# Optimization experiments

Measured on AMD Instinct MI355X. Metric: run time of the kernel, lower is better.

Reference implementation:

```python
"""One inference step of a 1-layer hybrid streaming encoder (parallel head groups: chunked spatial-gating MLP + differential attention with T5 relative bias), adaLN-conditioned, for two request groups sharing all weights.

Inputs:
  x_prompt (BATCH, SEQ, D_MODEL)      first SEQ frames of BATCH new streams (positions 0..SEQ-1)
  x_sample (DEC_BATCH, DEC_SEQ, D_MODEL) next frames of DEC_BATCH running streams (positions PAST_LEN..)
  cache_k  (DEPTH, DEC_BATCH, PAST_LEN, N_HEADS, 2*HEAD_DIM)  cached keys [k1|k2] per head
  cache_v  (DEPTH, DEC_BATCH, PAST_LEN, N_HEADS, V_HEAD_DIM)  cached values
  c_prompt (BATCH, D_MODEL), c_sample (DEC_BATCH, D_MODEL)    conditioning vectors
  followed by the weights.
Outputs (tuple):
  y_prompt      (BATCH, SEQ, D_MODEL)
  y_sample      (DEC_BATCH, DEC_SEQ, D_MODEL)
  new_k_prompt  (DEPTH, BATCH, SEQ, N_HEADS, 2*HEAD_DIM)
  new_v_prompt  (DEPTH, BATCH, SEQ, N_HEADS, V_HEAD_DIM)
  new_k_sample  (DEPTH, DEC_BATCH, DEC_SEQ, N_HEADS, 2*HEAD_DIM)
  new_v_sample  (DEPTH, DEC_BATCH, DEC_SEQ, N_HEADS, V_HEAD_DIM)
  new_gv_sample (DEPTH, DEC_BATCH, DEC_SEQ, MLP_GROUPS, MLP_GROUP_DIM)  normalised gate rows v of the open 128-chunk
"""
import math
import jax, jax.numpy as jnp
from jax import lax

D_MODEL = 2048
BATCH = 2
SEQ = 16384
DEPTH = 1
DEC_BATCH = 16
DEC_SEQ = 64
PAST_LEN = 2048

CHUNK = 64
MLP_WIDTH = D_MODEL // 2
ATTN_WIDTH = D_MODEL - MLP_WIDTH
MLP_GROUPS = 8
MLP_GROUP_DIM = MLP_WIDTH // MLP_GROUPS
MLP_CHUNK = 128
N_HEADS = 8
HEAD_DIM = ATTN_WIDTH // (2 * N_HEADS)
V_HEAD_DIM = 2 * HEAD_DIM
QK_WIDTH = N_HEADS * 2 * HEAD_DIM
V_WIDTH = N_HEADS * V_HEAD_DIM
IN_WIDTH = 2 * MLP_WIDTH + 2 * QK_WIDTH + V_WIDTH
D_FF = ((8 * D_MODEL // 3 + 255) // 256) * 256
N_BUCKETS = 32
MAX_DISTANCE = 128
Q_BLOCK = 128
EPS = 1e-6


def rmsnorm(x, g):
    xf = x.astype(jnp.float32)
    y = xf * lax.rsqrt(jnp.mean(xf * xf, axis=-1, keepdims=True) + EPS)
    return (y * g.astype(jnp.float32)).astype(x.dtype)


def layernorm(x, g, b):
    xf = x.astype(jnp.float32)
    mu = jnp.mean(xf, axis=-1, keepdims=True)
    var = jnp.mean(jnp.square(xf - mu), axis=-1, keepdims=True)
    y = (xf - mu) * lax.rsqrt(var + EPS)
    return (y * g.astype(jnp.float32) + b.astype(jnp.float32)).astype(x.dtype)


def modulate(h, shift, scale):
    return h * (1 + scale[:, None, :]) + shift[:, None, :]


def adaln(c, w, b, n):
    m = jnp.einsum('bd,de->be', jax.nn.silu(c), w) + b
    return jnp.split(m, n, axis=-1)


def t5_bucket(rel):
    nb = N_BUCKETS // 2
    max_exact = nb // 2
    ret = jnp.where(rel > 0, nb, 0)
    n = jnp.abs(rel)
    nf = jnp.maximum(n, 1).astype(jnp.float32)
    large = max_exact + (jnp.log(nf / max_exact) / math.log(MAX_DISTANCE / max_exact)
                         * (nb - max_exact)).astype(jnp.int32)
    large = jnp.minimum(large, nb - 1)
    return ret + jnp.where(n < max_exact, n, large)


def diff_attention(q, k, v, q_pos, k_pos, lam, rel_bias):
    bias = jnp.transpose(rel_bias[t5_bucket(k_pos[None, :] - q_pos[:, None])], (2, 0, 1)).astype(jnp.float32)
    allowed = (k_pos[None, :] // CHUNK) <= (q_pos[:, None] // CHUNK)
    logits = jnp.einsum('bqhtd,bkhtd->bthqk', q, k).astype(jnp.float32) * (HEAD_DIM ** -0.5) + bias[None, None]
    logits = jnp.where(allowed[None, None, None], logits, -jnp.inf)
    probs = jax.nn.softmax(logits, axis=-1)
    attn = probs[:, 0] - lam * probs[:, 1]
    return jnp.einsum('bhqk,bkhd->bqhd', attn.astype(v.dtype), v)


def prompt_attention(q, k, v, pos, lam, rel_bias):
    B, S = q.shape[:2]
    nb = S // Q_BLOCK
    qb = jnp.swapaxes(q.reshape(B, nb, Q_BLOCK, N_HEADS, 2, HEAD_DIM), 0, 1)
    pb = pos.reshape(nb, Q_BLOCK)
    out = lax.map(lambda a: diff_attention(a[0], k, v, a[1], pos, lam, rel_bias), (qb, pb))
    return jnp.swapaxes(out, 0, 1).reshape(B, S, N_HEADS, V_HEAD_DIM)


def diff_lambda(lq1, lk1, lq2, lk2, lam_init):
    f = jnp.float32
    return (jnp.exp(jnp.sum(lq1.astype(f) * lk1.astype(f))) -
            jnp.exp(jnp.sum(lq2.astype(f) * lk2.astype(f))) + lam_init)


def mixer_in(x, shift, scale, g_norm, w_in, ln_g, ln_b):
    B, S = x.shape[:2]
    h = modulate(rmsnorm(x, g_norm), shift, scale)
    z = jnp.einsum('bsd,de->bse', h, w_in)
    o1 = MLP_WIDTH
    o2 = 2 * MLP_WIDTH
    o3 = o2 + QK_WIDTH
    o4 = o3 + QK_WIDTH
    u = jax.nn.gelu(z[..., :o1])
    gv = layernorm(jax.nn.gelu(z[..., o1:o2]), ln_g, ln_b)
    q = z[..., o2:o3].reshape(B, S, N_HEADS, 2, HEAD_DIM)
    k = z[..., o3:o4].reshape(B, S, N_HEADS, 2, HEAD_DIM)
    v = z[..., o4:].reshape(B, S, N_HEADS, V_HEAD_DIM)
    return u, gv, q, k, v


def spatial_gate(u, gv, w_s, b_s):
    T = u.shape[2]
    idx = jnp.arange(T)
    mask = (idx[None, :] // CHUNK) <= (idx[:, None] // CHUNK)
    w = jnp.where(mask[None], w_s[:, :T, :T], 0)
    mixed = jnp.einsum('gij,bnjgc->bnigc', w, gv) + jnp.transpose(b_s[:, :T])[None, None, :, :, None]
    return u * mixed


def mixer_out(x, m, a, gate, sub_g, lam_init, w_out):
    B, S = x.shape[:2]
    a = rmsnorm(a, sub_g) * (1 - lam_init)
    cat = jnp.concatenate([m.reshape(B, S, MLP_WIDTH), a.reshape(B, S, ATTN_WIDTH)], axis=-1)
    return x + gate[:, None, :] * jnp.einsum('bse,ed->bsd', cat, w_out)


def ffn_sublayer(x, shift, scale, gate, g_norm, w_ffn_in, w_ffn_out):
    h = modulate(rmsnorm(x, g_norm), shift, scale)
    zg, zu = jnp.split(jnp.einsum('bsd,df->bsf', h, w_ffn_in), 2, axis=-1)
    return x + gate[:, None, :] * jnp.einsum('bsf,fd->bsd', jax.nn.silu(zg) * zu, w_ffn_out)


def setup_inputs(seed: int = 0) -> dict:
    key = jax.random.key(seed)
    ks = jax.random.split(key, 32)
    f = jnp.float32
    nrm = lambda k, s, sc: jax.random.normal(k, s, f) * sc
    D = D_MODEL
    return {
        'x_prompt': nrm(ks[0], (BATCH, SEQ, D), 1.0),
        'x_sample': nrm(ks[1], (DEC_BATCH, DEC_SEQ, D), 1.0),
        'cache_k': nrm(ks[2], (DEPTH, DEC_BATCH, PAST_LEN, N_HEADS, 2 * HEAD_DIM), 1.0),
        'cache_v': nrm(ks[3], (DEPTH, DEC_BATCH, PAST_LEN, N_HEADS, V_HEAD_DIM), 1.0),
        'c_prompt': nrm(ks[4], (BATCH, D), 1.0),
        'c_sample': nrm(ks[5], (DEC_BATCH, D), 1.0),
        'rel_bias': nrm(ks[6], (N_BUCKETS, N_HEADS), 0.5),
        'w_ada': nrm(ks[7], (DEPTH, D, 6 * D), 0.5 * D ** -0.5),
        'b_ada': nrm(ks[8], (DEPTH, 6 * D), 0.01),
        'w_ada_final': nrm(ks[9], (D, 2 * D), 0.5 * D ** -0.5),
        'b_ada_final': nrm(ks[10], (2 * D,), 0.01),
        'g_mix': 1.0 + nrm(ks[11], (DEPTH, D), 0.01),
        'g_ffn': 1.0 + nrm(ks[12], (DEPTH, D), 0.01),
        'g_final': 1.0 + nrm(ks[13], (D,), 0.01),
        'w_in': nrm(ks[14], (DEPTH, D, IN_WIDTH), D ** -0.5),
        'mlp_ln_g': 1.0 + nrm(ks[15], (DEPTH, MLP_WIDTH), 0.01),
        'mlp_ln_b': nrm(ks[16], (DEPTH, MLP_WIDTH), 0.01),
        'w_s': nrm(ks[17], (DEPTH, MLP_GROUPS, MLP_CHUNK, MLP_CHUNK), MLP_CHUNK ** -0.5),
        'b_s': 1.0 + nrm(ks[18], (DEPTH, MLP_GROUPS, MLP_CHUNK), 0.01),
        'lambda_q1': nrm(ks[19], (DEPTH, HEAD_DIM), 0.1),
        'lambda_k1': nrm(ks[20], (DEPTH, HEAD_DIM), 0.1),
        'lambda_q2': nrm(ks[21], (DEPTH, HEAD_DIM), 0.1),
        'lambda_k2': nrm(ks[22], (DEPTH, HEAD_DIM), 0.1),
        'sub_g': 1.0 + nrm(ks[23], (DEPTH, V_HEAD_DIM), 0.01),
        'w_out': nrm(ks[24], (DEPTH, D, D), D ** -0.5),
        'w_ffn_in': nrm(ks[25], (DEPTH, D, 2 * D_FF), D ** -0.5),
        'w_ffn_out': nrm(ks[26], (DEPTH, D_FF, D), D_FF ** -0.5),
    }


def reference(x_prompt, x_sample, cache_k, cache_v, c_prompt, c_sample, rel_bias,
              w_ada, b_ada, w_ada_final, b_ada_final, g_mix, g_ffn, g_final,
              w_in, mlp_ln_g, mlp_ln_b, w_s, b_s, lambda_q1, lambda_k1, lambda_q2, lambda_k2,
              sub_g, w_out, w_ffn_in, w_ffn_out):
    B, S, _ = x_prompt.shape
    DB, T, _ = x_sample.shape
    nc = S // MLP_CHUNK
    pos_p = jnp.arange(S, dtype=jnp.int32)
    q_pos_s = PAST_LEN + jnp.arange(T, dtype=jnp.int32)
    k_pos_s = jnp.arange(PAST_LEN + T, dtype=jnp.int32)
    xp, xs = x_prompt, x_sample
    kp_rows, vp_rows, ks_rows, vs_rows, gvs_rows = [], [], [], [], []
    for l in range(DEPTH):
        lam_init = 0.8 - 0.6 * math.exp(-0.3 * l)
        lam = diff_lambda(lambda_q1[l], lambda_k1[l], lambda_q2[l], lambda_k2[l], lam_init)

        sh1, sc1, gt1, sh2, sc2, gt2 = adaln(c_prompt, w_ada[l], b_ada[l], 6)
        u, gv, q, k, v = mixer_in(xp, sh1, sc1, g_mix[l], w_in[l], mlp_ln_g[l], mlp_ln_b[l])
        m = spatial_gate(u.reshape(B, nc, MLP_CHUNK, MLP_GROUPS, MLP_GROUP_DIM),
                         gv.reshape(B, nc, MLP_CHUNK, MLP_GROUPS, MLP_GROUP_DIM), w_s[l], b_s[l])
        a = prompt_attention(q, k, v, pos_p, lam, rel_bias)
        xp = mixer_out(xp, m, a, gt1, sub_g[l], lam_init, w_out[l])
        xp = ffn_sublayer(xp, sh2, sc2, gt2, g_ffn[l], w_ffn_in[l], w_ffn_out[l])
        kp_rows.append(k.reshape(B, S, N_HEADS, 2 * HEAD_DIM))
        vp_rows.append(v)

        sh1, sc1, gt1, sh2, sc2, gt2 = adaln(c_sample, w_ada[l], b_ada[l], 6)
        u, gv, q, k, v = mixer_in(xs, sh1, sc1, g_mix[l], w_in[l], mlp_ln_g[l], mlp_ln_b[l])
        gv_s = gv.reshape(DB, T, MLP_GROUPS, MLP_GROUP_DIM)
        m = spatial_gate(u.reshape(DB, 1, T, MLP_GROUPS, MLP_GROUP_DIM), gv_s[:, None], w_s[l], b_s[l])
        k_all = jnp.concatenate([cache_k[l].reshape(DB, PAST_LEN, N_HEADS, 2, HEAD_DIM), k], axis=1)
        v_all = jnp.concatenate([cache_v[l], v], axis=1)
        a = diff_attention(q, k_all, v_all, q_pos_s, k_pos_s, lam, rel_bias)
        xs = mixer_out(xs, m, a, gt1, sub_g[l], lam_init, w_out[l])
        xs = ffn_sublayer(xs, sh2, sc2, gt2, g_ffn[l], w_ffn_in[l], w_ffn_out[l])
        ks_rows.append(k.reshape(DB, T, N_HEADS, 2 * HEAD_DIM))
        vs_rows.append(v)
        gvs_rows.append(gv_s)

    shp, scp = adaln(c_prompt, w_ada_final, b_ada_final, 2)
    shs, scs = adaln(c_sample, w_ada_final, b_ada_final, 2)
    y_prompt = modulate(rmsnorm(xp, g_final), shp, scp)
    y_sample = modulate(rmsnorm(xs, g_final), shs, scs)
    new_k_prompt = jnp.stack(kp_rows)
    new_v_prompt = jnp.stack(vp_rows)
    new_k_sample = jnp.stack(ks_rows)
    new_v_sample = jnp.stack(vs_rows)
    new_gv_sample = jnp.stack(gvs_rows)
    return (y_prompt, y_sample, new_k_prompt, new_v_prompt, new_k_sample, new_v_sample, new_gv_sample)
```

## Files before the change

### kernel.hip

```cpp
#include <hip/hip_runtime.h>
#include <hip/hip_bf16.h>
#include <hip/hip_cooperative_groups.h>
#include <cstdio>
#include <cstdint>
#include <cmath>
namespace cg = cooperative_groups;
#ifndef PROBE_REP
#define PROBE_REP 0
#endif
__device__ __forceinline__ int opaque_i(int v) { asm volatile("" : "+s"(v)); return v; }
__device__ __forceinline__ int fresh_lane() { int l; asm volatile("v_mbcnt_lo_u32_b32 %0, -1, 0\n\tv_mbcnt_hi_u32_b32 %0, -1, %0" : "=v"(l)); return l; }
namespace pg8 {
#define PG8_LAS __attribute__((address_space(3)))
typedef unsigned short bf16_t;
typedef short bf16x8 __attribute__((ext_vector_type(8)));
typedef float f32x4 __attribute__((ext_vector_type(4)));
typedef unsigned u32x4 __attribute__((ext_vector_type(4)));
constexpr int BM = 256, BK = 64, HALF = 128, HTB = HALF * BK * 2  , STAGE_BYTES = 8 * HTB, NXCD = 8, WGM = 8;

__host__ __device__ __forceinline__ int lds_byte(int r, int c) { const int st = (r >> 4) * 2 + (c >> 5), rr = r & 15, cc = c & 31, ob = rr * 64 + cc * 2; return st * 1024 + (ob ^ (((ob >> 9) & 1) << 5)); }
__host__ __device__ __forceinline__ void stage_rc(int b, int& R, int& C) { const int st = b / 1024, sb = b % 1024, swz = sb ^ (((sb >> 9) & 1) << 5); R = (st >> 1) * 16 + swz / 64; C = (st & 1) * 32 + (swz % 64) / 2; }
__host__ __device__ __forceinline__ int perm32(int rho) { const int n = rho >> 4, i = rho & 15; return 8 * (i >> 2) + 4 * n + (i & 3); }

struct Unit { int pm, pn, k0, nt, split; };
// ... 408 lines not shown
    WAIT_BAR(0);                                              \
    DMA_K(3,0);                                               \
    ROT(); \
    int t=1; \
    for(;t+7<NT;t+=2){ \
      ASTEP(t,false,true,true,true,LATE);     WAIT_BAR(3); ROT(); \
      ASTEP(t+1,false,true,true,true,LATE);   WAIT_BAR(3); ROT(); \
    } \
    for(;t+1<NT;t+=2){ \
      ASTEP(t,false,(t+3<NT),(t+2<NT),(t+1<NT),LATE);       ENDW(t);   ROT(); \
      ASTEP(t+1,false,(t+4<NT),(t+3<NT),(t+2<NT),LATE);     ENDW(t+1); ROT(); \
    } \
    ASTEP(NT-1,false,false,false,false,LATE); \
    if(LATE){ pv4(o,vb0+VOFF(NT-1),__builtin_bit_cast(bf16x8,pw0),__builtin_bit_cast(bf16x8,pw1),__builtin_bit_cast(bf16x8,pw2),__builtin_bit_cast(bf16x8,pw3)); } \
  }while(0)
  if(wid>=4) __builtin_amdgcn_s_setprio(1);
  STEPS(true);
  __builtin_amdgcn_s_setprio(0);
  #undef STEPS
  #undef ASTEP
  #undef PVX
  #undef EX2
  #undef PK
  #undef RD8
  #undef MF
  #undef MX3
  {auto rr=__builtin_amdgcn_permlane32_swap(__float_as_uint(l_reg),__float_as_uint(l_reg),false,false);l_reg=__uint_as_float(rr[0])+__uint_as_float(rr[1]);}
  if(hi==0)wsf[32+r32]=l_reg;
  asm volatile("s_waitcnt vmcnt(0) lgkmcnt(0)\n\ts_barrier":::"memory");
  float rli[16];
  #pragma unroll
  for(int r=0;r<16;++r)rli[r]=__builtin_amdgcn_rcpf(wsf[32+crow(r,hi)]);
  bf16*Ow=O+(rowbase+q0+wid*QBLK)*ODM+h*128;
  { bf16*stg=(bf16*)(shm+wid*8192);
    #pragma unroll
    for(int r=0;r<16;++r){const int orow=crow(r,hi);
      #pragma unroll
      for(int d0=0;d0<4;++d0)stg[orow*128+d0*32+r32]=__float2bfloat16(o[d0][r]*rli[r]);}
    asm volatile("s_waitcnt lgkmcnt(0)":::"memory");
    #pragma unroll
    for(int i=0;i<8;++i){const int row=i*4+(lane>>4),ch=lane&15; const u32x4 v=*(const u32x4*)(stg+row*128+ch*8); ATTN_STORE16(Ow+(long)row*ODM+ch*8,v);} }
  asm volatile("s_waitcnt lgkmcnt(0)\n\ts_barrier":::"memory");
  #undef DMA_K
  #undef DMA_V
  #undef VOFF
  #undef ROT
  #undef ENDW
}
constexpr int ATTN_LDS_BYTES=LDS_BYTES;
#undef SBAR
#undef WAIT_BAR
}
#define LAS __attribute__((address_space(3)))
typedef unsigned short bf16;
typedef unsigned v4u __attribute__((ext_vector_type(4)));
typedef unsigned v2u __attribute__((ext_vector_type(2)));
typedef float f32x4 __attribute__((ext_vector_type(4)));
typedef short bf16x8 __attribute__((ext_vector_type(8)));
typedef float f32x16 __attribute__((ext_vector_type(16)));
#define LDS_WAIT() asm volatile("s_waitcnt lgkmcnt(0)" ::: "memory")
constexpr int NWAVES = 8, NTHR = 512;
constexpr int D = 2048, MROWS = 33792, MP = 32768, NIN = 5120, DFF = 5632;
constexpr float EPS = 1e-6f, LOG2E = 1.4426950408889634f;
constexpr size_t MiB = 1u << 20;
constexpr size_t WS_BAR = 983040, WS_MOD = 0, WS_MODF = 1 * MiB, WS_WIN = 2 * MiB, WS_WOUT = 22 * MiB, WS_WFI = 30 * MiB, WS_WFO = 74 * MiB, WS_H = 96 * MiB, WS_CAT = 228 * MiB,
                 WS_U = 360 * MiB, WS_G = 426 * MiB, WS_Q = 492 * MiB, WS_K = 558 * MiB, WS_V = 624 * MiB, WS_O = 690 * MiB, WS_F = 228 * MiB, WS_X1B = 690 * MiB, WS_X2B = 96 * MiB, WS_PART = 822 * MiB, WS_END = 854 * MiB;
constexpr long OUT_Y = 0, OUT_GVS = 138412032L;
constexpr int LDS_BYTES = 147456, RING_BYTES = 131072, BT_OFF = 126976;
static_assert(attn_body::ATTN_LDS_BYTES <= BT_OFF && BT_OFF + 8 * 196 * 4 <= LDS_BYTES, "LDS map");

__device__ __forceinline__ unsigned f2bf(float f) { unsigned u = __builtin_bit_cast(unsigned, f); return (u + 0x7fffu + ((u >> 16) & 1u)) >> 16; }
typedef float f32x2_pk __attribute__((ext_vector_type(2))); typedef __bf16 bf16x2_pk __attribute__((ext_vector_type(2)));
__device__ __forceinline__ unsigned pk2(float lo, float hi) { f32x2_pk v = {lo, hi}; bf16x2_pk b = __builtin_convertvector(v, bf16x2_pk); return __builtin_bit_cast(unsigned, b); }
__device__ __forceinline__ float bf2f(unsigned short h) { return __builtin_bit_cast(float, (unsigned)h << 16); }
__device__ __forceinline__ float bflo(unsigned w) { return __builtin_bit_cast(float, w << 16); }
__device__ __forceinline__ float bfhi(unsigned w) { return __builtin_bit_cast(float, w & 0xffff0000u); }
__device__ __forceinline__ float wave_sum(float v) {
#pragma unroll
    for (int o = 1; o < 64; o <<= 1) v += __shfl_xor(v, o);
    return v;
}
__device__ __forceinline__ int row_batch(int row) { return row < MP ? (row >> 14) : 2 + ((row - MP) >> 6); }

struct Args { const float* in[27]; float* out; unsigned char* ws; int ph_lo, ph_hi; };
enum { I_XP = 0, I_XS, I_CK, I_CV, I_CP, I_CS, I_RB, I_WADA, I_BADA, I_WADAF, I_BADAF, I_GMIX, I_GFFN, I_GFIN, I_WIN, I_LNG, I_LNB, I_WS, I_BS, I_LQ1, I_LK1, I_LQ2, I_LK2, I_SUBG, I_WOUT, I_WFI, I_WFO };

__device__ __forceinline__ void p0_transpose_item(const float* W, int K, int N, bf16* WT, int mode, LAS float* scr, int item, int lane) {
    const int nblk = N / 64, kb = item / nblk, nb = item % nblk, k0 = 64 * kb, n0 = 64 * nb;
    int rbase = n0;
    if (mode == 1) { const int j = n0 < DFF ? n0 : n0 - DFF; rbase = (j >> 7) * 256 + (n0 < DFF ? 0 : 128) + (j & 127); }
    const float* src = W + (size_t)k0 * N + n0 + lane;
    float wv[64];
#pragma unroll
    for (int i = 0; i < 64; ++i) wv[i] = src[(size_t)i * N];
#pragma unroll
    for (int i = 0; i < 64; ++i) scr[i * 65 + lane] = wv[i];
    LDS_WAIT(); asm volatile("" ::: "memory");
    const int c = lane & 7;
#pragma unroll
    for (int j = 0; j < 8; ++j) { const int n = (lane >> 3) + 8 * j; const LAS float* s = scr + (8 * c) * 65 + n;
        v4u o; o.x = pk2(s[0 * 65], s[1 * 65]); o.y = pk2(s[2 * 65], s[3 * 65]); o.z = pk2(s[4 * 65], s[5 * 65]); o.w = pk2(s[6 * 65], s[7 * 65]);
        *(v4u*)(WT + (size_t)(rbase + n) * K + k0 + 8 * c) = o; }
    LDS_WAIT(); asm volatile("" ::: "memory");
}
__device__ __forceinline__ void adaln_unit(const Args& a, LAS unsigned char* lds, int unit, int tid, int wave, int lane) {
    LAS float* sc = (LAS float*)lds;
    LAS float* red = (LAS float*)(lds + 18 * 1024 * 4);
    const int j0 = unit * 64; const bool fin = j0 >= 12288;
    const float* W = fin ? a.in[I_WADAF] : a.in[I_WADA]; const int N = fin ? 4096 : 12288; const int jc = (fin ? j0 - 12288 : j0) + lane;
    float acc[18];
#pragma unroll
    for (int r = 0; r < 18; ++r) acc[r] = 0.f;
    for (int kh = 0; kh < 2; ++kh) {
        __syncthreads();
        for (int i = tid; i < 18 * 1024; i += NTHR) { const int r = i >> 10, k = (i & 1023) + kh * 1024; const float c = r < 2 ? a.in[I_CP][r * 2048 + k] : a.in[I_CS][(r - 2) * 2048 + k];
            sc[i] = c / (1.0f + __expf(-c)); }
        __syncthreads();
        const int kb = wave * 128;
        for (int k = 0; k < 128; k += 16) {
            float w[16];
#pragma unroll
            for (int e = 0; e < 16; ++e) w[e] = W[(size_t)(kh * 1024 + kb + k + e) * N + jc];
#pragma unroll
            for (int q = 0; q < 4; ++q)
#pragma unroll
                for (int r = 0; r < 18; ++r) { const f32x4 s = *(const LAS f32x4*)(sc + r * 1024 + kb + k + 4 * q); acc[r] += s[0] * w[4 * q] + s[1] * w[4 * q + 1] + s[2] * w[4 * q + 2] + s[3] * w[4 * q + 3]; }
        }
    }
#pragma unroll
    for (int r = 0; r < 18; ++r) red[(wave * 18 + r) * 64 + lane] = acc[r];
    __syncthreads();
    for (int i = tid; i < 18 * 64; i += NTHR) { const int r = i >> 6, l = i & 63; float s = 0.f;
#pragma unroll
        for (int w = 0; w < 8; ++w) s += red[(w * 18 + r) * 64 + l];
        const int j = (fin ? j0 - 12288 : j0) + l;
        if (fin) ((float*)(a.ws + WS_MODF))[r * 4096 + j] = s + a.in[I_BADAF][j]; else ((float*)(a.ws + WS_MOD))[r * 12288 + j] = s + a.in[I_BADA][j]; }
    __syncthreads();
}
__device__ __forceinline__ void p0_prologue(const Args& a, LAS unsigned char* lds, int vcu, int G, int tid, int wave, int lane) {
    for (int rp = 0, nrp = opaque_i(((PROBE_REP >> 12) & 1) ? 2 : 1); rp < nrp; ++rp)
    for (int u = vcu; u < 256; u += G) adaln_unit(a, lds, u, tid, wave, lane);
    LAS float* scr = (LAS float*)(lds + wave * 17408);
    const int gw = vcu * NWAVES + wave, NGW = G * NWAVES;
    constexpr int I_1 = (D / 64) * (NIN / 64), I_2 = (D / 64) * (D / 64), I_3 = (D / 64) * (2 * DFF / 64), I_4 = (DFF / 64) * (D / 64);
    for (int it = gw; it < I_1 + I_2 + I_3 + I_4; it += NGW) {
        int r = it;
        if (r < I_1) { p0_transpose_item(a.in[I_WIN], D, NIN, (bf16*)(a.ws + WS_WIN), 0, scr, r, lane); continue; } r -= I_1;
        if (r < I_2) { p0_transpose_item(a.in[I_WOUT], D, D, (bf16*)(a.ws + WS_WOUT), 0, scr, r, lane); continue; } r -= I_2;
        if (r < I_3) { p0_transpose_item(a.in[I_WFI], D, 2 * DFF, (bf16*)(a.ws + WS_WFI), 1, scr, r, lane); continue; } r -= I_3;
        p0_transpose_item(a.in[I_WFO], DFF, D, (bf16*)(a.ws + WS_WFO), 0, scr, r, lane);
    }
}
template <bool F32OUT> __device__ __forceinline__ void norm_mod_rows(const float* fp, const float* fs, const bf16* bp, const bf16* bs, const float* g, const float* shift, const float* scale, int mstride, void* dst, int gw, int NGW, int lane, const float* part = nullptr, bf16* wb = nullptr) {
    for (int row = gw; row < MROWS; row += NGW) {
        const bool smp = row >= MP;
        const float* srcf = smp ? (fs ? fs + (size_t)(row - MP) * D : nullptr) : (fp ? fp + (size_t)row * D : nullptr);
        const bf16* srcb = (smp ? bs : bp) + (size_t)row * D;
        const int b = row_batch(row);
        f32x4 v[8]; float s = 0.f;
        if (srcf) {
#pragma unroll
            for (int j = 0; j < 8; ++j) v[j] = *(const f32x4*)(srcf + 4 * lane + 256 * j);
        } else {
#pragma unroll
            for (int j = 0; j < 8; ++j) { const v2u w = *(const v2u*)(srcb + 4 * lane + 256 * j); v[j] = (f32x4){bflo(w.x), bfhi(w.x), bflo(w.y), bfhi(w.y)}; }
        }
        if (part && smp) {
#pragma unroll
            for (int sp = 0; sp < 4; ++sp) { const float* pp = part + ((size_t)sp * (MROWS - MP) + (size_t)(row - MP)) * D + 4 * lane;
#pragma unroll
                for (int j = 0; j < 8; ++j) v[j] += *(const f32x4*)(pp + 256 * j); }
            if (wb) {
#pragma unroll
                for (int j = 0; j < 8; ++j) { v2u w; w.x = pk2(v[j][0], v[j][1]); w.y = pk2(v[j][2], v[j][3]); *(v2u*)(wb + (size_t)row * D + 4 * lane + 256 * j) = w; } }
        }
#pragma unroll
        for (int j = 0; j < 8; ++j) s += (v[j][0] * v[j][0] + v[j][1] * v[j][1]) + (v[j][2] * v[j][2] + v[j][3] * v[j][3]);
        const float rstd = 1.0f / sqrtf(wave_sum(s) * (1.0f / D) + EPS);
#pragma unroll
        for (int j = 0; j < 8; ++j) { const int col = 4 * lane + 256 * j;
            const f32x4 gg = *(const f32x4*)(g + col), sh = *(const f32x4*)(shift + (size_t)b * mstride + col), sc = *(const f32x4*)(scale + (size_t)b * mstride + col);
            const f32x4 o = (v[j] * rstd * gg) * (sc + 1.0f) + sh;
            if (F32OUT) *(f32x4*)((float*)dst + (size_t)row * D + col) = o;
            else { v2u w; w.x = pk2(o[0], o[1]); w.y = pk2(o[2], o[3]); *(v2u*)((bf16*)dst + (size_t)row * D + col) = w; } }
    }
}
__device__ __forceinline__ float diff_lambda(const Args& a, int lane) {
    const float s1 = wave_sum(a.in[I_LQ1][lane] * a.in[I_LK1][lane]), s2 = wave_sum(a.in[I_LQ2][lane] * a.in[I_LK2][lane]);
    return __expf(s1) - __expf(s2) + 0.2f;
}
__device__ __forceinline__ void bias_table(const Args& a, LAS float* bt, int tid) {
    for (int i = tid; i < 8 * 193; i += NTHR) { const int h = i / 193, idx = i % 193, rel = idx - 128, n = rel < 0 ? -rel : rel;
        int bk; if (n < 8) bk = n; else { const int q = (n * n) >> 6; bk = 8 + (31 - __clz(q)); if (bk > 15) bk = 15; }
        if (rel > 0) bk += 16;
        bt[h * 196 + idx] = (a.in[I_RB][bk * 8 + h] - a.in[I_RB][15 * 8 + h]) * LOG2E; }
}
__device__ __forceinline__ int crow(int r, int hi) { return (r & 3) + 8 * (r >> 2) + 4 * hi; }
__device__ __forceinline__ bf16x8 cvt8(f32x4 a, f32x4 b) { v4u w; w.x = pk2(a[0], a[1]); w.y = pk2(a[2], a[3]); w.z = pk2(b[0], b[1]); w.w = pk2(b[2], b[3]); return __builtin_bit_cast(bf16x8, w); }

constexpr int TSTR = 136;
__device__ __forceinline__ void unpack16(const v4u w0, const v4u w1, float* v) {
    v[0] = bflo(w0.x); v[1] = bfhi(w0.x); v[2] = bflo(w0.y); v[3] = bfhi(w0.y); v[4] = bflo(w0.z); v[5] = bfhi(w0.z); v[6] = bflo(w0.w); v[7] = bfhi(w0.w);
    v[8] = bflo(w1.x); v[9] = bfhi(w1.x); v[10] = bflo(w1.y); v[11] = bfhi(w1.y); v[12] = bflo(w1.z); v[13] = bfhi(w1.z); v[14] = bflo(w1.w); v[15] = bfhi(w1.w);
}
__device__ __forceinline__ void sgate_unit(const Args& a, LAS unsigned char* lds, int c, int tid, int wave, int lane) {
    asm volatile("" : "+v"(lane), "+v"(tid));
    const bool smp = c >= 256; const int T = smp ? 64 : 128; const int row0 = smp ? MP + 64 * (c - 256) : 128 * c;
    const bf16* Gb = (const bf16*)(a.ws + WS_G); const bf16* Ub = (const bf16*)(a.ws + WS_U); bf16* CAT = (bf16*)(a.ws + WS_CAT);
    LAS bf16* tile0 = (LAS bf16*)lds;
    LAS float* stats = (LAS float*)(lds + 65536);
    __syncthreads();
    for (int rb = 0; rb < 16; rb += 4) { const int rbase = wave * 16 + rb; if (rbase >= T) break;
        v4u w[4][2];
#pragma unroll
        for (int q = 0; q < 4; ++q) { const v4u* gp = (const v4u*)(Gb + (size_t)(row0 + rbase + q) * 1024 + lane * 16); w[q][0] = gp[0]; w[q][1] = gp[1]; }
        float s1[4], s2[4];
#pragma unroll
        for (int q = 0; q < 4; ++q) { float v[16]; unpack16(w[q][0], w[q][1], v); s1[q] = 0.f; s2[q] = 0.f;
#pragma unroll
            for (int e = 0; e < 16; ++e) { s1[q] += v[e]; s2[q] += v[e] * v[e]; } }
#pragma unroll
        for (int o = 1; o < 64; o <<= 1) {
#pragma unroll
            for (int q = 0; q < 4; ++q) { s1[q] += __shfl_xor(s1[q], o); s2[q] += __shfl_xor(s2[q], o); } }
#pragma unroll
        for (int q = 0; q < 4; ++q) { const float mean = s1[q] * (1.0f / 1024.0f); const float var = fmaxf(s2[q] * (1.0f / 1024.0f) - mean * mean, 0.f); const float rstd = 1.0f / sqrtf(var + EPS);
            if (lane == 0) { stats[(rbase + q) * 2] = mean; stats[(rbase + q) * 2 + 1] = rstd; } } }
    __syncthreads();
    const int hi = lane >> 5, r32 = lane & 31, iblk = wave & 3, cpair = wave >> 2;
    const bool act = iblk * 32 < T; const int nks = iblk < 2 ? 4 : 8;
    const int nch = T * 16 / NTHR;
    v4u gpre[4];
#define SG_ISSUE(g) do { _Pragma("unroll") for (int q = 0; q < 4; ++q) if (q < nch) { const int idx = tid + q * NTHR; gpre[q] = *(const v4u*)(Gb + (size_t)(row0 + (idx >> 4)) * 1024 + (g) * 128 + (idx & 15) * 8); } } while (0)
#define SG_COMMIT(g) do { LAS bf16* tl = tile0 + ((g) & 1) * 16384; _Pragma("unroll") for (int q = 0; q < 4; ++q) if (q < nch) { const int idx = tid + q * NTHR; const int row = idx >> 4, c8 = (idx & 15) * 8; const v4u w = gpre[q]; \
            const float mean = stats[row * 2], rstd = stats[row * 2 + 1]; \
            const float* lg = a.in[I_LNG] + (g) * 128 + c8; const float* lb = a.in[I_LNB] + (g) * 128 + c8; \
            const f32x4 g0 = *(const f32x4*)lg, g1 = *(const f32x4*)(lg + 4), b0 = *(const f32x4*)lb, b1 = *(const f32x4*)(lb + 4); \
            f32x4 x0 = {bflo(w.x), bfhi(w.x), bflo(w.y), bfhi(w.y)}, x1 = {bflo(w.z), bfhi(w.z), bflo(w.w), bfhi(w.w)}; \
            x0 = (x0 - mean) * rstd * g0 + b0; x1 = (x1 - mean) * rstd * g1 + b1; \
            if (smp) { float* o = a.out + OUT_GVS + (size_t)(row0 - MP + row) * 1024 + (g) * 128 + c8; *(f32x4*)o = x0; *(f32x4*)(o + 4) = x1; } \
            v4u o; o.x = pk2(x0[0], x0[1]); o.y = pk2(x0[2], x0[3]); o.z = pk2(x1[0], x1[1]); o.w = pk2(x1[2], x1[3]); \
            *(LAS v4u*)(tl + (c8 >> 5) * 4096 + row * 32 + (c8 & 31)) = o; } } while (0)
    SG_ISSUE(0); SG_COMMIT(0);
    __syncthreads();
    for (int g = 0; g < 8; ++g) {
        if (g < 7) SG_ISSUE(g + 1);
        if (act) {
            const LAS bf16* tile = tile0 + (g & 1) * 16384;
            const float* wrow = a.in[I_WS] + ((size_t)g * 128 + iblk * 32 + r32) * 128 + 4 * hi;
            f32x4 ar[8][2];
#pragma unroll
            for (int ks = 0; ks < 8; ++ks) if (ks < nks) { ar[ks][0] = *(const f32x4*)(wrow + ks * 16); ar[ks][1] = *(const f32x4*)(wrow + ks * 16 + 8); }
            unsigned uu[16];
#pragma unroll
            for (int r = 0; r < 16; ++r) { const int i = iblk * 32 + crow(r, hi); const size_t ro = (size_t)(row0 + i); const int col = g * 128 + cpair * 64 + r32;
                uu[r] = (unsigned)Ub[ro * 1024 + col] | ((unsigned)Ub[ro * 1024 + col + 32] << 16); }
            f32x16 acc0 = {}, acc1 = {};
#pragma unroll
            for (int ks = 0; ks < 8; ++ks) if (ks < nks) {
                const bf16x8 af = cvt8(ar[ks][0], ar[ks][1]);
                const attn_body::lds_cptr tp = (attn_body::lds_cptr)tile + (cpair * 2) * 8192 + ks * 1024 + ((lane >> 4) & 1) * 32 + (lane & 3) * 8 + (4 * hi + ((lane & 15) >> 2)) * 64;
                const attn_body::s16x4 l0 = attn_body::vtr(tp), h0 = attn_body::vtr(tp + 512), l1 = attn_body::vtr(tp + 8192), h1 = attn_body::vtr(tp + 8192 + 512);
                const bf16x8 b0 = {l0[0], l0[1], l0[2], l0[3], h0[0], h0[1], h0[2], h0[3]}, b1 = {l1[0], l1[1], l1[2], l1[3], h1[0], h1[1], h1[2], h1[3]};
                acc0 = __builtin_amdgcn_mfma_f32_32x32x16_bf16(af, b0, acc0, 0, 0, 0);
                acc1 = __builtin_amdgcn_mfma_f32_32x32x16_bf16(af, b1, acc1, 0, 0, 0);
            }
#pragma unroll
            for (int r = 0; r < 16; ++r) { const int i = iblk * 32 + crow(r, hi);
                const size_t ro = (size_t)(row0 + i); const int col = g * 128 + cpair * 64 + r32;
                const float bs = a.in[I_BS][g * 128 + i];
                CAT[ro * 2048 + col] = (bf16)f2bf(bflo(uu[r]) * (acc0[r] + bs)); CAT[ro * 2048 + col + 32] = (bf16)f2bf(bfhi(uu[r]) * (acc1[r] + bs)); }
        }
        if (g < 7) SG_COMMIT(g + 1);
        __syncthreads();
    }
#undef SG_ISSUE
#undef SG_COMMIT
}
__device__ __forceinline__ void sattn_unit(const Args& a, LAS unsigned char* lds, const LAS float* bt, int db, int h, int t, int tid, int wave, int lane) {
    asm volatile("" : "+v"(lane), "+v"(tid));
    const int qg = wave & 1, dvh = (wave >> 1) & 1, ksp = wave >> 2, hi = lane >> 5, r32 = lane & 31;
    const bf16* Qb = (const bf16*)(a.ws + WS_Q); const bf16* Kb = (const bf16*)(a.ws + WS_K); const bf16* Vb = (const bf16*)(a.ws + WS_V); bf16* Ob = (bf16*)(a.ws + WS_O);
    const float* CK = a.in[I_CK]; const float* CV = a.in[I_CV];
    const LAS float* bth = bt + h * 196;
    bf16x8 qr[4];
    { const bf16* qp = Qb + (size_t)(MP + db * 64 + qg * 32 + r32) * 1024 + h * 128 + t * 64 + hi * 8;
#pragma unroll
      for (int d0 = 0; d0 < 4; ++d0) qr[d0] = *(const bf16x8*)(qp + d0 * 16); }
    float m = -1e30f, l = 0.f; f32x16 o[2];
    o[0] = f32x16{}; o[1] = f32x16{};
    const unsigned klo = (unsigned)(r32 * 1024 + hi * 8), vlo = (unsigned)(hi * 4096 + dvh * 64 + r32), kco = (unsigned)((lane >> 4) * 1024 + (lane & 15) * 4);
    LAS float* kst = (LAS float*)(lds + 40960 + wave * 8704);
    f32x4 kr[8]; float vr[2][16];
#define SA_LOAD(K0) do { const float* kpu = CK + ((size_t)(db * 2048 + (K0)) * 8 + h) * 128 + t * 64; const float* vpu = CV + ((size_t)(db * 2048 + (K0)) * 8 + h) * 128; \
        _Pragma("unroll") for (int j = 0; j < 8; ++j) kr[j] = *(const f32x4*)(kpu + (kco + j * 4096)); \
        _Pragma("unroll") for (int e = 0; e < 8; ++e) { const float* r0 = vpu + crow(e, 0) * 1024; const float* r1 = vpu + (16 + crow(e, 0)) * 1024; \
            _Pragma("unroll") for (int d2 = 0; d2 < 2; ++d2) { vr[d2][e] = r0[vlo + d2 * 32]; vr[d2][8 + e] = r1[vlo + d2 * 32]; } } } while (0)
#define SA_CVT() do { _Pragma("unroll") for (int j = 0; j < 8; ++j) *(LAS f32x4*)(kst + ((lane >> 4) + 4 * j) * 68 + (lane & 15) * 4) = kr[j]; \
        _Pragma("unroll") for (int d0 = 0; d0 < 4; ++d0) { const LAS float* kp_ = kst + r32 * 68 + d0 * 16 + hi * 8; kf[d0] = cvt8(*(const LAS f32x4*)kp_, *(const LAS f32x4*)(kp_ + 4)); } \
        _Pragma("unroll") for (int d2 = 0; d2 < 2; ++d2) { \
            v4u w0, w1; w0.x = pk2(vr[d2][0], vr[d2][1]); w0.y = pk2(vr[d2][2], vr[d2][3]); w0.z = pk2(vr[d2][4], vr[d2][5]); w0.w = pk2(vr[d2][6], vr[d2][7]); \
            w1.x = pk2(vr[d2][8], vr[d2][9]); w1.y = pk2(vr[d2][10], vr[d2][11]); w1.z = pk2(vr[d2][12], vr[d2][13]); w1.w = pk2(vr[d2][14], vr[d2][15]); \
            vf[d2][0] = __builtin_bit_cast(bf16x8, w0); vf[d2][1] = __builtin_bit_cast(bf16x8, w1); } } while (0)
#define SA_COMPUTE(K0) do { f32x16 s = f32x16{}; \
        _Pragma("unroll") for (int d0 = 0; d0 < 4; ++d0) s = __builtin_amdgcn_mfma_f32_32x32x16_bf16(kf[d0], qr[d0], s, 0, 0, 0); \
        const int relb = (K0) - (2048 + qg * 32 + r32) + 128; float mx = -1e30f; \
        _Pragma("unroll") for (int r = 0; r < 16; ++r) { int idx = relb + crow(r, hi); idx = idx < 0 ? 0 : (idx > 192 ? 192 : idx); s[r] += bth[idx]; mx = fmaxf(mx, s[r]); } \
        mx = fmaxf(mx, __shfl_xor(mx, 32)); \
        const float mn = fmaxf(m, mx); \
        if (__any(mn > m)) { const float alpha = __builtin_amdgcn_exp2f(m - mn); l *= alpha; \
            _Pragma("unroll") for (int r = 0; r < 16; ++r) { const float ar = __shfl(alpha, crow(r, hi)); o[0][r] *= ar; o[1][r] *= ar; } } \
        m = mn; float rs = 0.f; \
        _Pragma("unroll") for (int r = 0; r < 16; ++r) { s[r] = __builtin_amdgcn_exp2f(s[r] - mn); rs += s[r]; } \
        l += rs; \
        v4u p0, p1; p0.x = pk2(s[0], s[1]); p0.y = pk2(s[2], s[3]); p0.z = pk2(s[4], s[5]); p0.w = pk2(s[6], s[7]); \
        p1.x = pk2(s[8], s[9]); p1.y = pk2(s[10], s[11]); p1.z = pk2(s[12], s[13]); p1.w = pk2(s[14], s[15]); \
        const bf16x8 pa0 = __builtin_bit_cast(bf16x8, p0), pa1 = __builtin_bit_cast(bf16x8, p1); \
        _Pragma("unroll") for (int d2 = 0; d2 < 2; ++d2) { \
            o[d2] = __builtin_amdgcn_mfma_f32_32x32x16_bf16(pa0, vf[d2][0], o[d2], 0, 0, 0); \
            o[d2] = __builtin_amdgcn_mfma_f32_32x32x16_bf16(pa1, vf[d2][1], o[d2], 0, 0, 0); } } while (0)
    const int tile0 = ksp * 33, nf = ksp ? 31 : 33;
    SA_LOAD(tile0 * 32);
    for (int it = 0; it < nf; ++it) {
        const int key0 = __builtin_amdgcn_readfirstlane((tile0 + it) * 32);
        bf16x8 kf[4]; bf16x8 vf[2][2];
        SA_CVT();
        if (it + 1 < nf) SA_LOAD(key0 + 32);
        SA_COMPUTE(key0);
    }
    if (ksp == 1) {
        for (int it = 0; it < 2; ++it) {
            const int key0 = 2048 + it * 32;
            bf16x8 kf[4]; bf16x8 vf[2][2];
            const bf16* kpu = Kb + (size_t)(MP + db * 64 + key0 - 2048) * 1024 + h * 128 + t * 64;
            const bf16* vpu = Vb + (size_t)(MP + db * 64 + key0 - 2048) * 1024 + h * 128;
#pragma unroll
            for (int d0 = 0; d0 < 4; ++d0) kf[d0] = *(const bf16x8*)(kpu + (klo + d0 * 16));
#pragma unroll
            for (int e = 0; e < 8; ++e) { const bf16* r0 = vpu + crow(e, 0) * 1024; const bf16* r1 = vpu + (16 + crow(e, 0)) * 1024;
#pragma unroll
                for (int d2 = 0; d2 < 2; ++d2) { vf[d2][0][e] = (short)r0[vlo + d2 * 32]; vf[d2][1][e] = (short)r1[vlo + d2 * 32]; } }
            SA_COMPUTE(key0);
        }
    }
#undef SA_LOAD
#undef SA_CVT
#undef SA_COMPUTE
    l += __shfl_xor(l, 32);
    LAS float* xo = (LAS float*)lds;
    LAS float* xm = (LAS float*)(lds + 4 * 2048 * 4);
    const int slot = wave & 3;
    __syncthreads();
    if (ksp == 1) {
#pragma unroll
        for (int i = 0; i < 2; ++i)
#pragma unroll
            for (int r = 0; r < 16; ++r) xo[(slot * 32 + i * 16 + r) * 64 + lane] = o[i][r];
        xm[(slot * 2 + 0) * 64 + lane] = m; xm[(slot * 2 + 1) * 64 + lane] = l; }
    __syncthreads();
    if (ksp == 0) {
        const float m1 = xm[(slot * 2 + 0) * 64 + lane], l1 = xm[(slot * 2 + 1) * 64 + lane];
        const float mn = fmaxf(m, m1), a0 = __builtin_amdgcn_exp2f(m - mn), a1 = __builtin_amdgcn_exp2f(m1 - mn);
        const float inv = 1.0f / (l * a0 + l1 * a1); const float f0 = a0 * inv, f1 = a1 * inv;
#pragma unroll
        for (int r = 0; r < 16; ++r) { const float g0 = __shfl(f0, crow(r, hi)), g1 = __shfl(f1, crow(r, hi));
            bf16* op = Ob + (size_t)(MP + db * 64 + qg * 32 + crow(r, hi)) * 2048 + h * 256 + t * 128 + dvh * 64 + r32;
#pragma unroll
            for (int i = 0; i < 2; ++i) op[i * 32] = (bf16)f2bf(o[i][r] * g0 + xo[(slot * 32 + i * 16 + r) * 64 + lane] * g1); } }
    __syncthreads();
}
__device__ __forceinline__ void combine_rows(const Args& a, float lam, int gw, int NGW, int lane) {
    const bf16* O = (const bf16*)(a.ws + WS_O); bf16* CAT = (bf16*)(a.ws + WS_CAT);
    const int h = lane >> 3, d0 = (lane & 7) * 16;
    float sg[16];
#pragma unroll
    for (int e = 0; e < 16; ++e) sg[e] = a.in[I_SUBG][d0 + e] * 0.8f;
    for (int row = gw; row < MROWS; row += NGW) {
        const v4u* p1 = (const v4u*)(O + (size_t)row * 2048 + h * 256 + d0); const v4u* p2 = (const v4u*)(O + (size_t)row * 2048 + h * 256 + 128 + d0);
        const v4u a0 = p1[0], a1 = p1[1], b0 = p2[0], b1 = p2[1];
        const unsigned aw[8] = {a0.x, a0.y, a0.z, a0.w, a1.x, a1.y, a1.z, a1.w}, bw[8] = {b0.x, b0.y, b0.z, b0.w, b1.x, b1.y, b1.z, b1.w};
        float d[16]; float q = 0.f;
#pragma unroll
        for (int e = 0; e < 8; ++e) { d[2 * e] = bflo(aw[e]) - lam * bflo(bw[e]); d[2 * e + 1] = bfhi(aw[e]) - lam * bfhi(bw[e]); q += d[2 * e] * d[2 * e] + d[2 * e + 1] * d[2 * e + 1]; }
        q += __shfl_xor(q, 1); q += __shfl_xor(q, 2); q += __shfl_xor(q, 4);
        const float rs = 1.0f / sqrtf(q * (1.0f / 128.0f) + EPS);
        v4u o0, o1;
        o0.x = pk2(d[0] * rs * sg[0], d[1] * rs * sg[1]); o0.y = pk2(d[2] * rs * sg[2], d[3] * rs * sg[3]); o0.z = pk2(d[4] * rs * sg[4], d[5] * rs * sg[5]); o0.w = pk2(d[6] * rs * sg[6], d[7] * rs * sg[7]);
        o1.x = pk2(d[8] * rs * sg[8], d[9] * rs * sg[9]); o1.y = pk2(d[10] * rs * sg[10], d[11] * rs * sg[11]); o1.z = pk2(d[12] * rs * sg[12], d[13] * rs * sg[13]); o1.w = pk2(d[14] * rs * sg[14], d[15] * rs * sg[15]);
        v4u* dst = (v4u*)(CAT + (size_t)row * 2048 + 1024 + h * 128 + d0); dst[0] = o0; dst[1] = o1;
    }
}

constexpr int NPH = 10;
__global__ void __launch_bounds__(NTHR, 2) fwd_megakernel(Args args) {
    extern __shared__ __attribute__((aligned(16))) unsigned char lds_raw[];
    LAS unsigned char* lds = (LAS unsigned char*)lds_raw;
    const int wave = __builtin_amdgcn_readfirstlane((int)threadIdx.x >> 6);
#define FRESH() const int lane = fresh_lane(); const int tid = wave * 64 + lane; (void)tid
    const int G = gridDim.x, bx = blockIdx.x; const int vcu = (G % 8 == 0) ? (bx % 8) * (G / 8) + bx / 8 : bx;
    const int gw = vcu * NWAVES + wave, NGW = G * NWAVES;
    cg::grid_group grid = cg::this_grid();
    const int lo = args.ph_lo, hi = args.ph_hi; int nbar = 0;
#ifndef PH_ONLY
#define PH_ONLY -1
#endif
#define IN(k) ((PH_ONLY < 0 || PH_ONLY == (k)) && lo <= (k) && (k) < hi)
#define REPS(k) _Pragma("nounroll") for (int rep_ = 0, nrep_ = opaque_i(((PROBE_REP >> (k)) & 1) ? 2 : 1); rep_ < nrep_; ++rep_)
#define SEAM(k) do { if (IN(k) && IN((k) + 1)) { if ((k) == 0) grid.sync(); else { ++nbar; \
        asm volatile("s_waitcnt vmcnt(0) lgkmcnt(0)" ::: "memory"); __syncthreads(); \
        if (wave == 0) { if (fresh_lane() == 0) { unsigned* ctr = (unsigned*)(args.ws + WS_BAR); \
            __builtin_amdgcn_fence(__ATOMIC_RELEASE, "agent"); asm volatile("s_waitcnt vmcnt(0)" ::: "memory"); \
            __hip_atomic_fetch_add(ctr, 1u, __ATOMIC_RELAXED, __HIP_MEMORY_SCOPE_AGENT); \
            const unsigned want = (unsigned)G * (unsigned)nbar; \
            while (__hip_atomic_load(ctr, __ATOMIC_RELAXED, __HIP_MEMORY_SCOPE_AGENT) < want) __builtin_amdgcn_s_sleep(2); \
            __builtin_amdgcn_fence(__ATOMIC_ACQUIRE, "agent"); asm volatile("s_waitcnt vmcnt(0)" ::: "memory"); } } \
        __syncthreads(); } } } while (0)
// ... 93 lines not shown
```

Measured before the change: 5.557 ms.

## Pad gate LDS tile rows and batch two rows per wave in norm_mod_rows

The spatial-gate LDS tile moves from a 32-column blocked layout read with transpose loads to a plain row-major tile padded to 136 columns. MFMA B operands are now gathered with eight scalar 16-bit LDS reads per fragment, and the A-fragment weight offsets change to match. Separately, norm_mod_rows now handles two rows per wave iteration, issuing both rows' global loads before processing either so more memory latency overlaps. The scalar LDS gathers add many more LDS instructions than the transpose reads did, and the two-row loads raise register pressure.

Measured after the change: 5.477 ms. No clear change (-1.4%).

```diff
diff --git a/kernel.hip b/kernel.hip
--- a/kernel.hip
+++ b/kernel.hip
@@ -584,38 +584,37 @@
     }
 }
 template <bool F32OUT> __device__ __forceinline__ void norm_mod_rows(const float* fp, const float* fs, const bf16* bp, const bf16* bs, const float* g, const float* shift, const float* scale, int mstride, void* dst, int gw, int NGW, int lane, const float* part = nullptr, bf16* wb = nullptr) {
-    for (int row = gw; row < MROWS; row += NGW) {
-        const bool smp = row >= MP;
-        const float* srcf = smp ? (fs ? fs + (size_t)(row - MP) * D : nullptr) : (fp ? fp + (size_t)row * D : nullptr);
-        const bf16* srcb = (smp ? bs : bp) + (size_t)row * D;
-        const int b = row_batch(row);
-        f32x4 v[8]; float s = 0.f;
-        if (srcf) {
-#pragma unroll
-            for (int j = 0; j < 8; ++j) v[j] = *(const f32x4*)(srcf + 4 * lane + 256 * j);
-        } else {
-#pragma unroll
-            for (int j = 0; j < 8; ++j) { const v2u w = *(const v2u*)(srcb + 4 * lane + 256 * j); v[j] = (f32x4){bflo(w.x), bfhi(w.x), bflo(w.y), bfhi(w.y)}; }
-        }
-        if (part && smp) {
-#pragma unroll
-            for (int sp = 0; sp < 4; ++sp) { const float* pp = part + ((size_t)sp * (MROWS - MP) + (size_t)(row - MP)) * D + 4 * lane;
-#pragma unroll
-                for (int j = 0; j < 8; ++j) v[j] += *(const f32x4*)(pp + 256 * j); }
-            if (wb) {
-#pragma unroll
-                for (int j = 0; j < 8; ++j) { v2u w; w.x = pk2(v[j][0], v[j][1]); w.y = pk2(v[j][2], v[j][3]); *(v2u*)(wb + (size_t)row * D + 4 * lane + 256 * j) = w; } }
-        }
-#pragma unroll
-        for (int j = 0; j < 8; ++j) s += (v[j][0] * v[j][0] + v[j][1] * v[j][1]) + (v[j][2] * v[j][2] + v[j][3] * v[j][3]);
-        const float rstd = 1.0f / sqrtf(wave_sum(s) * (1.0f / D) + EPS);
-#pragma unroll
-        for (int j = 0; j < 8; ++j) { const int col = 4 * lane + 256 * j;
-            const f32x4 gg = *(const f32x4*)(g + col), sh = *(const f32x4*)(shift + (size_t)b * mstride + col), sc = *(const f32x4*)(scale + (size_t)b * mstride + col);
-            const f32x4 o = (v[j] * rstd * gg) * (sc + 1.0f) + sh;
-            if (F32OUT) *(f32x4*)((float*)dst + (size_t)row * D + col) = o;
-            else { v2u w; w.x = pk2(o[0], o[1]); w.y = pk2(o[2], o[3]); *(v2u*)((bf16*)dst + (size_t)row * D + col) = w; } }
-    }
+#define NM_SRC(ROW, SRCF, SRCB) const bool smp_##ROW = (ROW) >= MP; \
+        const float* SRCF = smp_##ROW ? (fs ? fs + (size_t)((ROW) - MP) * D : nullptr) : (fp ? fp + (size_t)(ROW) * D : nullptr); \
+        const bf16* SRCB = (smp_##ROW ? bs : bp) + (size_t)(ROW) * D
+#define NM_LOAD(SRCF, SRCB, RF, RB) do { if (SRCF) { _Pragma("unroll") for (int j = 0; j < 8; ++j) RF[j] = *(const f32x4*)(SRCF + 4 * lane + 256 * j); } \
+        else { _Pragma("unroll") for (int j = 0; j < 8; ++j) RB[j] = *(const v2u*)(SRCB + 4 * lane + 256 * j); } } while (0)
+#define NM_PROC(ROW, SRCF, RF, RB) do { const int row = (ROW); const bool smp = row >= MP; const int b = row_batch(row); f32x4 v[8]; float s = 0.f; \
+        if (SRCF) { _Pragma("unroll") for (int j = 0; j < 8; ++j) v[j] = RF[j]; } \
+        else { _Pragma("unroll") for (int j = 0; j < 8; ++j) v[j] = (f32x4){bflo(RB[j].x), bfhi(RB[j].x), bflo(RB[j].y), bfhi(RB[j].y)}; } \
+        if (part && smp) { \
+            _Pragma("unroll") for (int sp = 0; sp < 4; ++sp) { const float* pp = part + ((size_t)sp * (MROWS - MP) + (size_t)(row - MP)) * D + 4 * lane; \
+                _Pragma("unroll") for (int j = 0; j < 8; ++j) v[j] += *(const f32x4*)(pp + 256 * j); } \
+            if (wb) { _Pragma("unroll") for (int j = 0; j < 8; ++j) { v2u w; w.x = pk2(v[j][0], v[j][1]); w.y = pk2(v[j][2], v[j][3]); *(v2u*)(wb + (size_t)row * D + 4 * lane + 256 * j) = w; } } } \
+        _Pragma("unroll") for (int j = 0; j < 8; ++j) s += (v[j][0] * v[j][0] + v[j][1] * v[j][1]) + (v[j][2] * v[j][2] + v[j][3] * v[j][3]); \
+        const float rstd = 1.0f / sqrtf(wave_sum(s) * (1.0f / D) + EPS); \
+        _Pragma("unroll") for (int j = 0; j < 8; ++j) { const int col = 4 * lane + 256 * j; \
+            const f32x4 gg = *(const f32x4*)(g + col), sh = *(const f32x4*)(shift + (size_t)b * mstride + col), sc = *(const f32x4*)(scale + (size_t)b * mstride + col); \
+            const f32x4 o = (v[j] * rstd * gg) * (sc + 1.0f) + sh; \
+            if (F32OUT) *(f32x4*)((float*)dst + (size_t)row * D + col) = o; \
+            else { v2u w; w.x = pk2(o[0], o[1]); w.y = pk2(o[2], o[3]); *(v2u*)((bf16*)dst + (size_t)row * D + col) = w; } } } while (0)
+    for (int row0 = gw; row0 < MROWS; row0 += 2 * NGW) {
+        const int row1 = row0 + NGW; const bool has1 = row1 < MROWS;
+        f32x4 rf0[8], rf1[8]; v2u rb0[8], rb1[8];
+        NM_SRC(row0, sf0, sb0); NM_SRC(row1, sf1, sb1);
+        NM_LOAD(sf0, sb0, rf0, rb0);
+        if (has1) NM_LOAD(sf1, sb1, rf1, rb1);
+        NM_PROC(row0, sf0, rf0, rb0);
+        if (has1) NM_PROC(row1, sf1, rf1, rb1);
+    }
+#undef NM_SRC
+#undef NM_LOAD
+#undef NM_PROC
 }
 __device__ __forceinline__ float diff_lambda(const Args& a, int lane) {
     const float s1 = wave_sum(a.in[I_LQ1][lane] * a.in[I_LK1][lane]), s2 = wave_sum(a.in[I_LQ2][lane] * a.in[I_LK2][lane]);
@@ -640,7 +639,7 @@
     const bool smp = c >= 256; const int T = smp ? 64 : 128; const int row0 = smp ? MP + 64 * (c - 256) : 128 * c;
     const bf16* Gb = (const bf16*)(a.ws + WS_G); const bf16* Ub = (const bf16*)(a.ws + WS_U); bf16* CAT = (bf16*)(a.ws + WS_CAT);
     LAS bf16* tile0 = (LAS bf16*)lds;
-    LAS float* stats = (LAS float*)(lds + 65536);
+    LAS float* stats = (LAS float*)(lds + 2 * 128 * TSTR * 2);
     __syncthreads();
     for (int rb = 0; rb < 16; rb += 4) { const int rbase = wave * 16 + rb; if (rbase >= T) break;
         v4u w[4][2];
@@ -664,7 +663,7 @@
     const int nch = T * 16 / NTHR;
     v4u gpre[4];
 #define SG_ISSUE(g) do { _Pragma("unroll") for (int q = 0; q < 4; ++q) if (q < nch) { const int idx = tid + q * NTHR; gpre[q] = *(const v4u*)(Gb + (size_t)(row0 + (idx >> 4)) * 1024 + (g) * 128 + (idx & 15) * 8); } } while (0)
-#define SG_COMMIT(g) do { LAS bf16* tl = tile0 + ((g) & 1) * 16384; _Pragma("unroll") for (int q = 0; q < 4; ++q) if (q < nch) { const int idx = tid + q * NTHR; const int row = idx >> 4, c8 = (idx & 15) * 8; const v4u w = gpre[q]; \
+#define SG_COMMIT(g) do { LAS bf16* tl = tile0 + ((g) & 1) * 128 * TSTR; _Pragma("unroll") for (int q = 0; q < 4; ++q) if (q < nch) { const int idx = tid + q * NTHR; const int row = idx >> 4, c8 = (idx & 15) * 8; const v4u w = gpre[q]; \
             const float mean = stats[row * 2], rstd = stats[row * 2 + 1]; \
             const float* lg = a.in[I_LNG] + (g) * 128 + c8; const float* lb = a.in[I_LNB] + (g) * 128 + c8; \
             const f32x4 g0 = *(const f32x4*)lg, g1 = *(const f32x4*)(lg + 4), b0 = *(const f32x4*)lb, b1 = *(const f32x4*)(lb + 4); \
@@ -672,17 +671,17 @@
             x0 = (x0 - mean) * rstd * g0 + b0; x1 = (x1 - mean) * rstd * g1 + b1; \
             if (smp) { float* o = a.out + OUT_GVS + (size_t)(row0 - MP + row) * 1024 + (g) * 128 + c8; *(f32x4*)o = x0; *(f32x4*)(o + 4) = x1; } \
             v4u o; o.x = pk2(x0[0], x0[1]); o.y = pk2(x0[2], x0[3]); o.z = pk2(x1[0], x1[1]); o.w = pk2(x1[2], x1[3]); \
-            *(LAS v4u*)(tl + (c8 >> 5) * 4096 + row * 32 + (c8 & 31)) = o; } } while (0)
+            *(LAS v4u*)(tl + row * TSTR + c8) = o; } } while (0)
     SG_ISSUE(0); SG_COMMIT(0);
     __syncthreads();
     for (int g = 0; g < 8; ++g) {
         if (g < 7) SG_ISSUE(g + 1);
         if (act) {
-            const LAS bf16* tile = tile0 + (g & 1) * 16384;
-            const float* wrow = a.in[I_WS] + ((size_t)g * 128 + iblk * 32 + r32) * 128 + 4 * hi;
+            const LAS bf16* tile = tile0 + (g & 1) * 128 * TSTR;
+            const float* wrow = a.in[I_WS] + ((size_t)g * 128 + iblk * 32 + r32) * 128 + 8 * hi;
             f32x4 ar[8][2];
 #pragma unroll
-            for (int ks = 0; ks < 8; ++ks) if (ks < nks) { ar[ks][0] = *(const f32x4*)(wrow + ks * 16); ar[ks][1] = *(const f32x4*)(wrow + ks * 16 + 8); }
+            for (int ks = 0; ks < 8; ++ks) if (ks < nks) { ar[ks][0] = *(const f32x4*)(wrow + ks * 16); ar[ks][1] = *(const f32x4*)(wrow + ks * 16 + 4); }
             unsigned uu[16];
 #pragma unroll
             for (int r = 0; r < 16; ++r) { const int i = iblk * 32 + crow(r, hi); const size_t ro = (size_t)(row0 + i); const int col = g * 128 + cpair * 64 + r32;
@@ -691,9 +690,10 @@
 #pragma unroll
             for (int ks = 0; ks < 8; ++ks) if (ks < nks) {
                 const bf16x8 af = cvt8(ar[ks][0], ar[ks][1]);
-                const attn_body::lds_cptr tp = (attn_body::lds_cptr)tile + (cpair * 2) * 8192 + ks * 1024 + ((lane >> 4) & 1) * 32 + (lane & 3) * 8 + (4 * hi + ((lane & 15) >> 2)) * 64;
-                const attn_body::s16x4 l0 = attn_body::vtr(tp), h0 = attn_body::vtr(tp + 512), l1 = attn_body::vtr(tp + 8192), h1 = attn_body::vtr(tp + 8192 + 512);
-                const bf16x8 b0 = {l0[0], l0[1], l0[2], l0[3], h0[0], h0[1], h0[2], h0[3]}, b1 = {l1[0], l1[1], l1[2], l1[3], h1[0], h1[1], h1[2], h1[3]};
+                const LAS bf16* tp = tile + (ks * 16 + 8 * hi) * TSTR + cpair * 64 + r32;
+                bf16x8 b0, b1;
+#pragma unroll
+                for (int e = 0; e < 8; ++e) { b0[e] = (short)tp[e * TSTR]; b1[e] = (short)tp[e * TSTR + 32]; }
                 acc0 = __builtin_amdgcn_mfma_f32_32x32x16_bf16(af, b0, acc0, 0, 0, 0);
                 acc1 = __builtin_amdgcn_mfma_f32_32x32x16_bf16(af, b1, acc1, 0, 0, 0);
             }
```
